# Performance work log

Measured on AMD Instinct MI355X. Metric: run time of the kernel, lower is better.

## Reference

```python
"""Hybrid decoder layer: macaron SwiGLU FFN -> parallel gated token mixers (LongNet-style dilated sliding-window attention with T5 relative bias  ||  S5 diagonal complex state-space layer + GLU) -> macaron SwiGLU FFN -> final RMSNorm.

Inputs:  x (BATCH, SEQ, D_MODEL) float32, plus per-layer weights stacked on a leading DEPTH axis
         and one T5 relative-bias table (N_BUCKETS, N_ATTN_HEADS) shared by all layers.
Output:  (BATCH, SEQ, D_MODEL).
All token mixing is causal: position t only reads positions <= t.
"""
import math
import jax, jax.numpy as jnp
from jax import lax

D_MODEL = 1024
BATCH = 4
SEQ = 8192
DEPTH = 1

HEAD_DIM = 64
HEADS_PER_GROUP = 4
DILATED_GROUPS = ((128, 1), (512, 4), (2048, 16))
N_ATTN_GROUPS = len(DILATED_GROUPS)
N_ATTN_HEADS = N_ATTN_GROUPS * HEADS_PER_GROUP
ATTN_WIDTH = N_ATTN_HEADS * HEAD_DIM
ATTN_OUT_WIDTH = HEADS_PER_GROUP * HEAD_DIM
BLOCK = 128
N_BUCKETS = 32
MAX_DISTANCE = 2048
NEG_INF = -1e30
SSM_GROUP = 16
SSM_WIDTH = 512
SSM_GROUPS = SSM_WIDTH // SSM_GROUP
SSM_STATE = 64
DT_MIN = 1e-3
DT_MAX = 1e-1
D_FF = 2816
EPS = 1e-6
IN_WIDTH = 3 * ATTN_WIDTH + SSM_WIDTH + 2 * D_MODEL


def rms_norm(x, g):
    xf = x.astype(jnp.float32)
    y = xf * lax.rsqrt(jnp.mean(xf * xf, axis=-1, keepdims=True) + EPS)
    return (y * g.astype(jnp.float32)).astype(x.dtype)


def swiglu(h, w_gate, w_up, w_down):
    return (jax.nn.silu(h @ w_gate) * (h @ w_up)) @ w_down


def t5_bucket(dist):
    """Causal T5 bucket of a non-negative token distance (int32 array)."""
    max_exact = N_BUCKETS // 2
    d = jnp.maximum(dist, 1).astype(jnp.float32)
    large = max_exact + (jnp.log(d / max_exact) / math.log(MAX_DISTANCE / max_exact)
                         * (N_BUCKETS - max_exact)).astype(jnp.int32)
    large = jnp.minimum(large, N_BUCKETS - 1)
    return jnp.where(dist < max_exact, dist, large)


def dilated_group_attention(q, k, v, bias_table_g, window, dilation):
    """q,k,v: (B, L, H, Dh), q pre-scaled. Query t attends to t, t-d, t-2d, ... t-window.
    Keys are gathered by stride: the sequence is split into `dilation` residue subsequences,
    on each of which the pattern is a causal band of window//dilation steps, evaluated on
    128-query blocks against (previous block, current block).
    Returns o (B, L, H, Dh) float32 and log softmax-denominator lse (B, L, H)."""
    B, L, H, Dh = q.shape
    M = L // dilation
    n_steps = window // dilation
    nb = -(-M // BLOCK)
    Mp = nb * BLOCK

    def to_sub(t):
        t = t.reshape(B, M, dilation, H, Dh).transpose(0, 2, 1, 3, 4).reshape(B * dilation, M, H, Dh)
        t = jnp.pad(t, ((0, 0), (0, Mp - M), (0, 0), (0, 0)))
        return t.reshape(B * dilation, nb, BLOCK, H, Dh)

    def with_prev(t):
        prev = jnp.pad(t, ((0, 0), (1, 0), (0, 0), (0, 0), (0, 0)))[:, :-1]
        return jnp.concatenate([prev, t], axis=2)

    qs = to_sub(q).astype(jnp.float32)
    kb = with_prev(to_sub(k)).astype(jnp.float32)
    vb = with_prev(to_sub(v)).astype(jnp.float32)

    qi = jnp.arange(BLOCK)[:, None]
    kj = jnp.arange(2 * BLOCK)[None, :]
    steps = qi + BLOCK - kj
    band = (steps >= 0) & (steps <= n_steps)
    first_ok = (jnp.arange(nb)[:, None] > 0) | (kj >= BLOCK)
    mask = band[None] & first_ok[:, None, :]
    bucket = t5_bucket(jnp.maximum(steps, 0) * dilation)
    bias = bias_table_g.astype(jnp.float32)[bucket].transpose(2, 0, 1)

    logits = jnp.einsum('bnqhd,bnkhd->bhnqk', qs, kb) + bias[None, :, None]
    logits = jnp.where(mask[None, None], logits, NEG_INF)
    m = jnp.max(logits, axis=-1, keepdims=True)
    p = jnp.exp(logits - m)
    denom = jnp.sum(p, axis=-1)
    o = jnp.einsum('bhnqk,bnkhd->bnqhd', p, vb) / denom.transpose(0, 2, 3, 1)[..., None]
    lse = m[..., 0] + jnp.log(denom)

    o = o.reshape(B * dilation, Mp, H, Dh)[:, :M]
    o = o.reshape(B, dilation, M, H, Dh).transpose(0, 2, 1, 3, 4).reshape(B, L, H, Dh)
    lse = lse.transpose(0, 2, 3, 1).reshape(B * dilation, Mp, H)[:, :M]
    lse = lse.reshape(B, dilation, M, H).transpose(0, 2, 1, 3).reshape(B, L, H)
    return o, lse


def s5_mixer(u, a_re, a_im, log_dt, b_re, b_im, c_re, c_im, d_skip):
    """u: (B, L, SSM_WIDTH). Each group of 16 channels drives one 64-dim complex diagonal
    state (MIMO), ZOH discretised with a per-group step; y = Re(C s) + D u."""
    B, L, _ = u.shape
    uf = u.astype(jnp.float32).reshape(B, L, SSM_GROUPS, SSM_GROUP)
    lam_re = a_re.astype(jnp.float32)
    lam_im = a_im.astype(jnp.float32)
    dt = jnp.exp(log_dt.astype(jnp.float32))[:, None]
    mag = jnp.exp(lam_re * dt)
    ab_re = mag * jnp.cos(lam_im * dt)
    ab_im = mag * jnp.sin(lam_im * dt)
    den = lam_re * lam_re + lam_im * lam_im
    xr = ab_re - 1.0
    coef_re = (xr * lam_re + ab_im * lam_im) / den
    coef_im = (ab_im * lam_re - xr * lam_im) / den
    br = b_re.astype(jnp.float32)
    bi = b_im.astype(jnp.float32)
    bb_re = coef_re[..., None] * br - coef_im[..., None] * bi
    bb_im = coef_re[..., None] * bi + coef_im[..., None] * br
    bu_re = jnp.einsum('gnc,blgc->lbgn', bb_re, uf)
    bu_im = jnp.einsum('gnc,blgc->lbgn', bb_im, uf)
    a_seq_re = jnp.broadcast_to(ab_re[None, None], (L, 1, SSM_GROUPS, SSM_STATE))
    a_seq_im = jnp.broadcast_to(ab_im[None, None], (L, 1, SSM_GROUPS, SSM_STATE))

    def combine(left, right):
        al_re, al_im, bl_re, bl_im = left
        ar_re, ar_im, brr, bri = right
        return (al_re * ar_re - al_im * ar_im,
                al_re * ar_im + al_im * ar_re,
                ar_re * bl_re - ar_im * bl_im + brr,
                ar_re * bl_im + ar_im * bl_re + bri)

    _, _, s_re, s_im = lax.associative_scan(combine, (a_seq_re, a_seq_im, bu_re, bu_im), axis=0)
    y = (jnp.einsum('gcn,lbgn->blgc', c_re.astype(jnp.float32), s_re)
         - jnp.einsum('gcn,lbgn->blgc', c_im.astype(jnp.float32), s_im)
         + d_skip.astype(jnp.float32).reshape(SSM_GROUPS, SSM_GROUP) * uf)
    return y.reshape(B, L, SSM_WIDTH).astype(u.dtype)


def setup_inputs(seed: int = 0) -> dict:
    key = jax.random.key(seed)
    ks = iter(jax.random.split(key, 32))
    f32 = jnp.float32

    def nrm(shape, scale):
        return jax.random.normal(next(ks), shape, f32) * scale

    def gain(shape):
        return 1.0 + 0.05 * jax.random.normal(next(ks), shape, f32)

    L_ = DEPTH
    n_idx = jnp.arange(SSM_STATE, dtype=f32)
    return {
        "x": jax.random.normal(next(ks), (BATCH, SEQ, D_MODEL), f32),
        "ffn1_norm": gain((L_, D_MODEL)),
        "ffn1_w_gate": nrm((L_, D_MODEL, D_FF), D_MODEL ** -0.5),
        "ffn1_w_up": nrm((L_, D_MODEL, D_FF), D_MODEL ** -0.5),
        "ffn1_w_down": nrm((L_, D_FF, D_MODEL), D_FF ** -0.5),
        "mix_norm": gain((L_, D_MODEL)),
        "w_in": nrm((L_, D_MODEL, IN_WIDTH), D_MODEL ** -0.5),
        "gate_bias": nrm((L_, 2 * D_MODEL), 0.1),
        "rel_bias_table": nrm((N_BUCKETS, N_ATTN_HEADS), 0.5),
        "ssm_a_re": -0.5 + nrm((L_, SSM_GROUPS, SSM_STATE), 0.01),
        "ssm_a_im": math.pi * n_idx + nrm((L_, SSM_GROUPS, SSM_STATE), 0.01),
        "ssm_log_dt": jax.random.uniform(next(ks), (L_, SSM_GROUPS), f32,
                                         math.log(DT_MIN), math.log(DT_MAX)),
        "ssm_b_re": nrm((L_, SSM_GROUPS, SSM_STATE, SSM_GROUP), (2 * SSM_GROUP) ** -0.5),
        "ssm_b_im": nrm((L_, SSM_GROUPS, SSM_STATE, SSM_GROUP), (2 * SSM_GROUP) ** -0.5),
        "ssm_c_re": nrm((L_, SSM_GROUPS, SSM_GROUP, SSM_STATE), (2 * SSM_STATE) ** -0.5),
        "ssm_c_im": nrm((L_, SSM_GROUPS, SSM_GROUP, SSM_STATE), (2 * SSM_STATE) ** -0.5),
        "ssm_d": nrm((L_, SSM_WIDTH), 1.0),
        "ssm_w_glu": nrm((L_, SSM_WIDTH, 2 * SSM_WIDTH), SSM_WIDTH ** -0.5),
        "w_attn_branch": nrm((L_, ATTN_OUT_WIDTH, D_MODEL), ATTN_OUT_WIDTH ** -0.5),
        "w_ssm_branch": nrm((L_, SSM_WIDTH, D_MODEL), SSM_WIDTH ** -0.5),
        "w_out": nrm((L_, D_MODEL, D_MODEL), D_MODEL ** -0.5),
        "ffn2_norm": gain((L_, D_MODEL)),
        "ffn2_w_gate": nrm((L_, D_MODEL, D_FF), D_MODEL ** -0.5),
        "ffn2_w_up": nrm((L_, D_MODEL, D_FF), D_MODEL ** -0.5),
        "ffn2_w_down": nrm((L_, D_FF, D_MODEL), D_FF ** -0.5),
        "final_norm": gain((D_MODEL,)),
    }


def reference(x, ffn1_norm, ffn1_w_gate, ffn1_w_up, ffn1_w_down, mix_norm, w_in, gate_bias,
              rel_bias_table, ssm_a_re, ssm_a_im, ssm_log_dt, ssm_b_re, ssm_b_im, ssm_c_re,
              ssm_c_im, ssm_d, ssm_w_glu, w_attn_branch, w_ssm_branch, w_out, ffn2_norm,
              ffn2_w_gate, ffn2_w_up, ffn2_w_down, final_norm):
    B, L, _ = x.shape
    scale = HEAD_DIM ** -0.5
    for l in range(DEPTH):
        x = x + 0.5 * swiglu(rms_norm(x, ffn1_norm[l]), ffn1_w_gate[l], ffn1_w_up[l], ffn1_w_down[l])

        h = rms_norm(x, mix_norm[l])
        z = h @ w_in[l]
        c0 = ATTN_WIDTH
        q = z[..., :c0].reshape(B, L, N_ATTN_HEADS, HEAD_DIM) * scale
        k = z[..., c0:2 * c0].reshape(B, L, N_ATTN_HEADS, HEAD_DIM)
        v = z[..., 2 * c0:3 * c0].reshape(B, L, N_ATTN_HEADS, HEAD_DIM)
        c1 = 3 * c0
        u = z[..., c1:c1 + SSM_WIDTH]
        c2 = c1 + SSM_WIDTH
        g_attn = jax.nn.sigmoid(z[..., c2:c2 + D_MODEL] + gate_bias[l, :D_MODEL])
        g_ssm = jax.nn.sigmoid(z[..., c2 + D_MODEL:] + gate_bias[l, D_MODEL:])

        outs, lses = [], []
        for g, (window, dilation) in enumerate(DILATED_GROUPS):
            hs = slice(g * HEADS_PER_GROUP, (g + 1) * HEADS_PER_GROUP)
            o_g, lse_g = dilated_group_attention(q[:, :, hs], k[:, :, hs], v[:, :, hs],
                                                 rel_bias_table[:, hs], window, dilation)
            outs.append(o_g)
            lses.append(lse_g)
        o_stack = jnp.stack(outs, axis=2)
        w_grp = jax.nn.softmax(jnp.stack(lses, axis=2), axis=2)
        o_attn = jnp.sum(w_grp[..., None] * o_stack, axis=2).reshape(B, L, ATTN_OUT_WIDTH)
        y_attn = o_attn.astype(x.dtype) @ w_attn_branch[l]

        y_s = jax.nn.gelu(s5_mixer(u, ssm_a_re[l], ssm_a_im[l], ssm_log_dt[l], ssm_b_re[l],
                                   ssm_b_im[l], ssm_c_re[l], ssm_c_im[l], ssm_d[l]))
        glu = y_s @ ssm_w_glu[l]
        y_s = glu[..., :SSM_WIDTH] * jax.nn.sigmoid(glu[..., SSM_WIDTH:])
        y_ssm = y_s @ w_ssm_branch[l]

        x = x + (g_attn * y_attn + g_ssm * y_ssm) @ w_out[l]

        x = x + 0.5 * swiglu(rms_norm(x, ffn2_norm[l]), ffn2_w_gate[l], ffn2_w_up[l], ffn2_w_down[l])
    return rms_norm(x, final_norm)
```

## Files before the change

kernel.hip:

```cpp
#include <hip/hip_runtime.h>
#include <hip/hip_cooperative_groups.h>
#include <cstdio>
#include <cstdint>
#include <cmath>
namespace cg = cooperative_groups;
#ifndef ONE_LAUNCH
#define ONE_LAUNCH 1
#endif
namespace pg8 {
#define PG8_LAS __attribute__((address_space(3)))
typedef unsigned short bf16_t;
typedef short bf16x8 __attribute__((ext_vector_type(8)));
typedef float f32x4 __attribute__((ext_vector_type(4)));
typedef unsigned u32x4 __attribute__((ext_vector_type(4)));
constexpr int BM = 256, BK = 64, HALF = 128, HTB = HALF * BK * 2  , STAGE_BYTES = 8 * HTB, NXCD = 8, WGM = 8;

__host__ __device__ __forceinline__ int lds_byte(int r, int c) { const int st = (r >> 4) * 2 + (c >> 5), rr = r & 15, cc = c & 31, ob = rr * 64 + cc * 2; return st * 1024 + (ob ^ (((ob >> 9) & 1) << 5)); }
__host__ __device__ __forceinline__ void stage_rc(int b, int& R, int& C) { const int st = b / 1024, sb = b % 1024, swz = sb ^ (((sb >> 9) & 1) << 5); R = (st >> 1) * 16 + swz / 64; C = (st & 1) * 32 + (swz % 64) / 2; }
__host__ __device__ __forceinline__ int perm32(int rho) { const int n = rho >> 4, i = rho & 15; return 8 * (i >> 2) + 4 * n + (i & 3); }

struct Unit { int pm, pn; };
struct Gemm { const bf16_t* A; const bf16_t* Bt; int M, N, K, lda, ldb, mtpg; size_t bgs; };

struct StaticOrder {
// ... 35 lines not shown
                f32x4 o[2];
#pragma unroll
                for (int n = 0; n < 2; ++n) { const f32x4 g = acc[ai][0][m][n] * rs, up = acc[ai][1][m][n] * rs; o[n] = g * sigm4(g) * up; }
                *(u32x4*)(O + (size_t)row * ldo + col0) = pack8(o[0], o[1]);
            }
    }
};
struct EpiResid {
    static constexpr bool PERM = true, AFTER_DRAIN = false;
    const float* base; float* out; bf16_t* xb; float* ss; float alpha;
    __device__ __forceinline__ void operator()(const f32x4 (&acc)[2][2][4][2], const Unit& u, int wr, int wc, int fr, int fq) const {
        const int col0 = u.pn * BM + wc * 32 + 8 * fq;
#pragma unroll
        for (int ai = 0; ai < 2; ++ai)
#pragma unroll
            for (int m = 0; m < 4; ++m) {
                const int row = u.pm * BM + ai * HALF + wr * 64 + m * 16 + fr; float sq = 0.f;
#pragma unroll
                for (int bj = 0; bj < 2; ++bj) {
                    const size_t off = (size_t)row * DM + col0 + bj * HALF;
                    const f32x4 b0 = *(const f32x4*)(base + off), b1 = *(const f32x4*)(base + off + 4);
                    const f32x4 x0 = b0 + acc[ai][bj][m][0] * alpha, x1 = b1 + acc[ai][bj][m][1] * alpha;
                    *(f32x4*)(out + off) = x0; *(f32x4*)(out + off + 4) = x1;
                    if (xb) *(u32x4*)(xb + off) = pack8(x0, x1);
                    sq += (x0[0] * x0[0] + x0[1] * x0[1]) + (x0[2] * x0[2] + x0[3] * x0[3]) + (x1[0] * x1[0] + x1[1] * x1[1]) + (x1[2] * x1[2] + x1[3] * x1[3]);
                }
                if (ss) { sq += __shfl_xor(sq, 16); sq += __shfl_xor(sq, 32); if (fq == 0) unsafeAtomicAdd(ss + row, sq); }
                asm volatile("" ::: "memory");
            }
    }
};
struct EpiZ {
    static constexpr bool PERM = true, AFTER_DRAIN = false;
    bf16_t *Q, *K, *Vt, *U, *G; const float* ss; const float* gbias;
    __device__ __forceinline__ void operator()(const f32x4 (&acc)[2][2][4][2], const Unit& u, int wr, int wc, int fr, int fq) const {
        const int pn = u.pn;
#pragma unroll
        for (int ai = 0; ai < 2; ++ai)
#pragma unroll
            for (int m = 0; m < 4; ++m) {
                const int row = u.pm * BM + ai * HALF + wr * 64 + m * 16 + fr; const float rs = row_rs(ss, row);
                const int b = row >> 13, tt = row & (SEQL - 1);
#pragma unroll
                for (int bj = 0; bj < 2; ++bj) {
                    f32x4 z0 = acc[ai][bj][m][0] * rs, z1 = acc[ai][bj][m][1] * rs;
                    const int ct = bj * HALF + wc * 32 + 8 * fq;
                    if (pn < 9) {
                        const int seg = pn / 3, cs = (pn - seg * 3) * BM + ct, h = cs >> 6, dd0 = cs & 63, sh = 2 * (h >> 2);
                        const int tp = ((tt & ((1 << sh) - 1)) << (13 - sh)) + (tt >> sh);
                        const size_t bh = (size_t)(b * 12 + h);
                        if (seg == 0) { z0 = z0 * 0.125f; z1 = z1 * 0.125f; *(u32x4*)(Q + (bh * SEQL + tp) * 64 + dd0) = pack8(z0, z1); }
                        else if (seg == 1) { *(u32x4*)(K + (bh * SEQL + tp) * 64 + dd0) = pack8(z0, z1); }
                        else { const u32x4 w = pack8(z0, z1); bf16_t* vp = Vt + (bh * 64 + dd0) * SEQL + tp;
                            vp[0 * SEQL] = (bf16_t)(w.x & 0xffffu); vp[1 * SEQL] = (bf16_t)(w.x >> 16); vp[2 * SEQL] = (bf16_t)(w.y & 0xffffu); vp[3 * SEQL] = (bf16_t)(w.y >> 16);
                            vp[4 * SEQL] = (bf16_t)(w.z & 0xffffu); vp[5 * SEQL] = (bf16_t)(w.z >> 16); vp[6 * SEQL] = (bf16_t)(w.w & 0xffffu); vp[7 * SEQL] = (bf16_t)(w.w >> 16); }
                    } else if (pn < 11) {
                        const int cu = (pn - 9) * BM + ct, gg = cu >> 4;
                        *(u32x4*)(U + ((size_t)(gg * 1024 + b * 256 + (tt >> 5)) * 640 + (tt & 31) * 16 + (cu & 15))) = pack8(z0, z1);
                    } else {
                        const int cg_ = (pn - 11) * BM + ct;
                        const f32x4 g0 = *(const f32x4*)(gbias + cg_), g1 = *(const f32x4*)(gbias + cg_ + 4);
                        z0 = sigm4(z0 + g0); z1 = sigm4(z1 + g1);
                        *(u32x4*)(G + (size_t)row * 2048 + cg_) = pack8(z0, z1);
                    }
                }
            }
    }
};
struct EpiGateMul {
    static constexpr bool PERM = true, AFTER_DRAIN = false;
    bf16_t* O; const bf16_t* Gt;
    __device__ __forceinline__ void operator()(const f32x4 (&acc)[2][2][4][2], const Unit& u, int wr, int wc, int fr, int fq) const {
        const int col0 = u.pn * BM + wc * 32 + 8 * fq;
#pragma unroll
        for (int ai = 0; ai < 2; ++ai)
#pragma unroll
            for (int m = 0; m < 4; ++m) {
                const int row = u.pm * BM + ai * HALF + wr * 64 + m * 16 + fr;
#pragma unroll
                for (int bj = 0; bj < 2; ++bj) {
                    const int c = col0 + bj * HALF; f32x4 g0, g1; unpack8(*(const u32x4*)(Gt + (size_t)row * 2048 + c), g0, g1);
                    *(u32x4*)(O + (size_t)row * DM + c) = pack8(acc[ai][bj][m][0] * g0, acc[ai][bj][m][1] * g1);
                }
                asm volatile("" ::: "memory");
            }
    }
};
struct EpiGlu {
// ... 164 lines not shown
        if constexpr (!Epi::AFTER_DRAIN) { E(acc, cur, wr, wc, fr, fq); S.done(cur); }
        if (!has_next) break;
#pragma unroll
        for (int a = 0; a < 2; ++a)
#pragma unroll
            for (int b = 0; b < 2; ++b)
#pragma unroll
                for (int m = 0; m < 4; ++m)
#pragma unroll
                    for (int n = 0; n < 2; ++n) acc[a][b][m][n] = (f32x4){0.f, 0.f, 0.f, 0.f};
        cur = nxt; cA = nA; cB = nB; ++ui;
        if constexpr (ALIGN_EPI) { if (wr == 1) PG8_BAR; }
    }
    PG8_WAIT_V(0);
    if constexpr (!ALIGN_EPI) { if (wr == 0) PG8_BAR; }
    PG8_BAR;
    if constexpr (Epi::AFTER_DRAIN) { E.fused(acc, cur, wr, wc, fr, fq, lds, wid, lane); S.done(cur); }
#undef PG8_SA
#undef PG8_SB
#undef PG8_STAGE
#undef PG8_LDA
#undef PG8_LDB
#undef PG8_MMA
#undef PG8_WAIT_V
#undef PG8_WAIT_L
#undef PG8_BAR
#undef PG8_SCHED
}
}

using pg8::bf16_t; using pg8::bf16x8; using pg8::f32x4; using pg8::u32x4;
typedef float f32x2 __attribute__((ext_vector_type(2)));
typedef unsigned u32x2 __attribute__((ext_vector_type(2)));
#define LAS __attribute__((address_space(3)))
constexpr int NWAVES = 8, NTHREADS = 512;
constexpr int T = 32768, D = 1024, L = 8192, NB = 4, FF = 2816, INW = 4864, NH = 12;
constexpr float EPS = 1e-6f;
constexpr int LDS_BYTES = 147456;
constexpr int N_PHASES = 13;

constexpr size_t MiB = 1u << 20, KiB = 1u << 10;
constexpr size_t WS_SS1 = 0, WS_SS2 = 128 * KiB, WS_SS3 = 256 * KiB, WS_SSD = 384 * KiB;
constexpr size_t WS_BBAR = 576 * KiB;
constexpr size_t WS_LUT = 832 * KiB;
constexpr size_t WS_BAR = 848 * KiB;
constexpr size_t WS_APOW = 896 * KiB;
constexpr size_t WS_WGU1 = 2 * MiB, WS_WD1 = 13 * MiB, WS_WIN = WS_WD1 + 5632 * KiB, WS_WA = WS_WIN + 9728 * KiB, WS_WGLU = WS_WA + 512 * KiB,
                 WS_WS = WS_WGLU + 1 * MiB, WS_WOUT = WS_WS + 1 * MiB, WS_WGU2 = WS_WOUT + 2 * MiB, WS_WD2 = WS_WGU2 + 11 * MiB, WS_WEND = WS_WD2 + 5632 * KiB;
static_assert(WS_WEND <= 50 * MiB && WS_APOW + 32 * 64 * 66 * 4 <= 2 * MiB, "weights / control region");
constexpr size_t WS_XB = 50 * MiB;
constexpr size_t WS_OC = WS_XB, WS_YG = WS_XB + 16 * MiB, WS_X = WS_XB + 48 * MiB;
constexpr size_t WS_RA = 114 * MiB;
constexpr size_t WS_A1 = WS_RA, WS_Q = WS_RA, WS_K = WS_RA + 48 * MiB, WS_VT = WS_RA + 96 * MiB, WS_BTX = WS_RA + 144 * MiB, WS_BTY = WS_RA + 152 * MiB;
constexpr size_t WS_M1 = WS_RA, WS_YS = WS_RA + 64 * MiB, WS_MG = WS_RA + 96 * MiB;
constexpr size_t WS_G = 290 * MiB;
constexpr size_t WS_OG = 418 * MiB, WS_LSE = 466 * MiB, WS_AY = 468 * MiB, WS_END = 508 * MiB;
constexpr int CN = 32, AYP = 640;
constexpr size_t BAR_ZERO_BYTES = 16 * KiB;
#define XB_TMO      128
#define XB_XCNT(j)  (256  + 64 * (j))
#define XB_XSUB(j)  (1280 + 64 * (j))
#define XB_XGEN(j)  (2304 + 64 * (j))
#define XB_TOP      3328
#define XB_TOPGEN   3392
#define XCD_BAR_WORDS 3456
#define XB_SPIN_CAP (1u << 18)
// ... 39 lines not shown
        const unsigned old = xb_add(&bar[XB_XSUB(b.x)], 1u);
        const unsigned gen = old / nloc;
        if (old + 1u == (gen + 1u) * nloc) {
            __builtin_amdgcn_fence(__ATOMIC_RELEASE, "agent");
            asm volatile("s_waitcnt vmcnt(0)" ::: "memory");
            const unsigned og = xb_add(&bar[XB_TOP], 1u);
            const unsigned tg = og / nx;
            if (og + 1u == (tg + 1u) * nx) xb_add(&bar[XB_TOPGEN], 1u);
            else XB_SPIN(xb_ld(&bar[XB_TOPGEN]) == tg, bar);
            __builtin_amdgcn_fence(__ATOMIC_ACQUIRE, "agent");
            xb_add(&bar[XB_XGEN(b.x)], 1u);
            asm volatile("s_waitcnt vmcnt(0)" ::: "memory");
        } else {
            XB_SPIN(xb_ld(&bar[XB_XGEN(b.x)]) == gen, bar);
            __builtin_amdgcn_fence(__ATOMIC_ACQUIRE, "agent");
            asm volatile("s_waitcnt vmcnt(0)" ::: "memory");
        }
    }
    __syncthreads();
}

struct Params { const float* in[26]; float* out; unsigned char* ws; int ph_lo, ph_hi; unsigned char bk[3][136]; };

__device__ __forceinline__ float wave_sum(float v) {
#pragma unroll
    for (int o = 1; o < 64; o <<= 1) v += __shfl_xor(v, o);
    return v;
}
__device__ __forceinline__ unsigned f2bf(float f) { unsigned u = __builtin_bit_cast(unsigned, f); return (u + 0x7fffu + ((u >> 16) & 1u)) >> 16; }
__device__ __forceinline__ unsigned pk2(float lo, float hi) { return f2bf(lo) | (f2bf(hi) << 16); }
#define LDS_WAIT() asm volatile("s_waitcnt lgkmcnt(0)" ::: "memory")

__device__ __forceinline__ void transpose_item(const float* W, int K, int N, bf16_t* WT, int k0, int n0, int rowbase, const float* gain, LAS float* scr, int lane) {
#pragma unroll 8
    for (int i = 0; i < 32; ++i) { const int kk = 2 * i + (lane >> 5); float v = W[(size_t)(k0 + kk) * N + n0 + (lane & 31)]; if (gain) v *= gain[k0 + kk]; scr[kk * 33 + (lane & 31)] = v; }
    LDS_WAIT();
    const int c = lane & 7;
#pragma unroll
    for (int j = 0; j < 4; ++j) { const int n = (lane >> 3) + 8 * j; const LAS float* s = scr + (8 * c) * 33 + n;
        u32x4 o; o.x = pk2(s[0 * 33], s[1 * 33]); o.y = pk2(s[2 * 33], s[3 * 33]); o.z = pk2(s[4 * 33], s[5 * 33]); o.w = pk2(s[6 * 33], s[7 * 33]);
        *(u32x4*)(WT + (size_t)(rowbase + n) * K + k0 + 8 * c) = o; }
    LDS_WAIT();
}
__device__ __forceinline__ int tdesc_row(int mode, int N, int n0) {
    if (mode == 0) return n0;
    if (mode == 1) return (n0 >> 7) * 256 + (n0 & 127);
    if (mode == 2) return (n0 >> 7) * 256 + 128 + (n0 & 127);
    const int half = N >> 1; const int j = n0 < half ? n0 : n0 - half; return (j >> 7) * 256 + (n0 < half ? 0 : 128) + (j & 127);
}

__device__ __forceinline__ float gelu_tanh(float x) {
    const float u = 0.7978845608028654f * (x + 0.044715f * x * x * x);
    const float e = __expf(2.f * u);
    const float th = 1.f - 2.f * __builtin_amdgcn_rcpf(e + 1.f);
    return 0.5f * x * (1.f + th);
}

__device__ __forceinline__ pg8::Gemm mk_gemm(const bf16_t* A, const bf16_t* Bt, int M, int N, int K) { return pg8::Gemm{A, Bt, M, N, K, K, K, 1 << 30, (size_t)0}; }

__global__ void __launch_bounds__(NTHREADS, 2) fwd_kernel(Params P) {
    extern __shared__ __attribute__((aligned(16))) unsigned char lds_raw[];
    LAS unsigned char* lds = (LAS unsigned char*)lds_raw;
    const int tid = threadIdx.x, lane = tid & 63, wave = __builtin_amdgcn_readfirstlane(tid >> 6);
    const int G = gridDim.x, bid = blockIdx.x;
    const int gw = bid * NWAVES + wave, NGW = G * NWAVES;
    unsigned char* ws = P.ws;
    float* ss1 = (float*)(ws + WS_SS1); float* ss2 = (float*)(ws + WS_SS2); float* ss3 = (float*)(ws + WS_SS3);
    float* bbar = (float*)(ws + WS_BBAR); float* lutg = (float*)(ws + WS_LUT); float* apow = (float*)(ws + WS_APOW);
    bf16_t* Wgu1 = (bf16_t*)(ws + WS_WGU1); bf16_t* Wd1 = (bf16_t*)(ws + WS_WD1); bf16_t* Win = (bf16_t*)(ws + WS_WIN); bf16_t* Wa = (bf16_t*)(ws + WS_WA);
    bf16_t* Wglu = (bf16_t*)(ws + WS_WGLU); bf16_t* Wsb = (bf16_t*)(ws + WS_WS); bf16_t* Wout = (bf16_t*)(ws + WS_WOUT); bf16_t* Wgu2 = (bf16_t*)(ws + WS_WGU2); bf16_t* Wd2 = (bf16_t*)(ws + WS_WD2);
    bf16_t* XB = (bf16_t*)(ws + WS_XB); bf16_t* Oc = (bf16_t*)(ws + WS_OC); bf16_t* Yg = (bf16_t*)(ws + WS_YG); float* Xs = (float*)(ws + WS_X);
    bf16_t* A1 = (bf16_t*)(ws + WS_A1); bf16_t* Qp = (bf16_t*)(ws + WS_Q); bf16_t* Kp = (bf16_t*)(ws + WS_K); bf16_t* Vtp = (bf16_t*)(ws + WS_VT);
    bf16_t* BtX = (bf16_t*)(ws + WS_BTX); bf16_t* BtY = (bf16_t*)(ws + WS_BTY); bf16_t* AY = (bf16_t*)(ws + WS_AY);
    bf16_t* M1 = (bf16_t*)(ws + WS_M1); bf16_t* Ys = (bf16_t*)(ws + WS_YS); bf16_t* MG = (bf16_t*)(ws + WS_MG);
    bf16_t* Gt = (bf16_t*)(ws + WS_G); bf16_t* Og = (bf16_t*)(ws + WS_OG); float* LSE = (float*)(ws + WS_LSE);
    const float* x = P.in[0];
    float* dumF = (float*)(ws + WS_G); bf16_t* dumB = (bf16_t*)(ws + WS_M1); float* ssd = (float*)(ws + WS_SSD);
    float* out = P.out;
    const int lo = P.ph_lo, hi = P.ph_hi;
    volatile LAS unsigned* misc = (volatile LAS unsigned*)(lds + 131072 + 64);
    if (tid < 2) misc[tid] = 0u;
    __syncthreads();
    XcdBarrier bar; bar.bar = (unsigned*)(ws + WS_BAR); bar.x = 0; bar.st = nullptr;
    if (hi - lo > 1) bar = xcd_barrier_post((unsigned*)(ws + WS_BAR), misc);
#ifndef REPEAT_PH
#define REPEAT_PH (-1)
#endif
#ifndef REPEAT_N
#define REPEAT_N 1
#endif
#define REPS(k) (((k) == REPEAT_PH) ? 1 + REPEAT_N : 1)
#ifndef PHMASK
#define PHMASK 0xFFFF
#endif
#define IN_PH(k) ((((PHMASK) >> (k)) & 1) && lo <= (k) && (k) < hi)
#define SEAM(k) do { if (IN_PH(k) && IN_PH((k) + 1)) { if ((k) == 0) cg::this_grid().sync(); else xcd_barrier(bar); } } while (0)

    if (IN_PH(0)) for (int rep = 0; rep < REPS(0); ++rep) {
        LAS float* scr = (LAS float*)(lds + wave * 16384);
        int itbase = 0;
#define DO_MAT(Wp, Kd, Nd, WTp, MODE, GAIN) do { const int nblk = (Nd) / 32, nit = ((Kd) / 64) * nblk; const int first = (gw - (itbase % NGW) + NGW) % NGW; \
            for (int it = first; it < nit; it += NGW) { const int kb = it / nblk, nb = it % nblk; transpose_item((Wp), (Kd), (Nd), (WTp), 64 * kb, 32 * nb, tdesc_row((MODE), (Nd), 32 * nb), (GAIN), scr, lane); } \
            itbase += nit; } while (0)
        DO_MAT(P.in[2], D, FF, Wgu1, 1, (const float*)nullptr); DO_MAT(P.in[3], D, FF, Wgu1, 2, (const float*)nullptr); DO_MAT(P.in[4], FF, D, Wd1, 0, (const float*)nullptr);
        DO_MAT(P.in[6], D, INW, Win, 0, P.in[5]); DO_MAT(P.in[18], 256, D, Wa, 0, (const float*)nullptr); DO_MAT(P.in[17], 512, D, Wglu, 3, (const float*)nullptr);
        DO_MAT(P.in[19], 512, D, Wsb, 0, (const float*)nullptr); DO_MAT(P.in[20], D, D, Wout, 0, (const float*)nullptr);
        DO_MAT(P.in[22], D, FF, Wgu2, 1, P.in[21]); DO_MAT(P.in[23], D, FF, Wgu2, 2, P.in[21]); DO_MAT(P.in[24], FF, D, Wd2, 0, (const float*)nullptr);
#undef DO_MAT
        { const float* g1 = P.in[1];
          for (int r = gw; r < T; r += NGW) {
            const f32x4* xr = (const f32x4*)(x + (size_t)r * D) + lane; f32x4 v[4]; float s = 0.f;
#pragma unroll
            for (int j = 0; j < 4; ++j) { v[j] = xr[64 * j]; s += (v[j][0] * v[j][0] + v[j][1] * v[j][1]) + (v[j][2] * v[j][2] + v[j][3] * v[j][3]); }
            const float rinv = 1.0f / sqrtf(wave_sum(s) * (1.0f / D) + EPS);
            u32x2* o8 = (u32x2*)(XB + (size_t)r * D) + lane;
#pragma unroll
            for (int j = 0; j < 4; ++j) { const f32x4 gg = ((const f32x4*)g1)[lane + 64 * j]; u32x2 w; w.x = pk2(v[j][0] * rinv * gg[0], v[j][1] * rinv * gg[1]); w.y = pk2(v[j][2] * rinv * gg[2], v[j][3] * rinv * gg[3]); o8[64 * j] = w; }
          } }
        for (int i = bid * NTHREADS + tid; i < 3 * T; i += G * NTHREADS) ((float*)(ws + WS_SS1))[i] = 0.f;
        for (int i = bid * NTHREADS + tid; i < 32 * 64; i += G * NTHREADS) {
            const int g = i >> 6;
            const float dt = expf(P.in[11][g]), lre = P.in[9][i], lim = P.in[10][i];
            const float zr = lre * dt, zi = lim * dt, em1 = expm1f(zr), mag = em1 + 1.0f, cz = cosf(zi), sz = sinf(zi), sh = sinf(0.5f * zi);
            const float abim = mag * sz;
            const float xr = em1 * cz - 2.0f * sh * sh;
            const float den = lre * lre + lim * lim;
            const float cre = (xr * lre + abim * lim) / den, cim = (abim * lre - xr * lim) / den;
            for (int p = 0; p <= 32; ++p) { const float mp = expf(zr * (float)p), ang = zi * (float)p; apow[(size_t)i * 66 + 2 * p] = mp * cosf(ang); apow[(size_t)i * 66 + 2 * p + 1] = mp * sinf(ang); }
            for (int c = 0; c < 16; ++c) { const float br = P.in[12][i * 16 + c], bi = P.in[13][i * 16 + c];
                bbar[i * 32 + c] = cre * br - cim * bi; bbar[i * 32 + 16 + c] = cre * bi + cim * br; }
        }
        for (int i = bid * NTHREADS + tid; i < 12 * 132; i += G * NTHREADS) { const int h = i / 132, s = i % 132; lutg[i] = (s <= 128) ? P.in[8][(int)P.bk[h >> 2][s] * 12 + h] : 0.f; }
    }
    SEAM(0);

    if (IN_PH(1)) for (int rep = 0; rep < REPS(1); ++rep) {
        const pg8::Gemm g = mk_gemm(XB, Wgu1, T, 2 * FF, D); pg8::StaticOrder S; S.init(T, 2 * FF, G, bid);
        pg8::EpiSwiglu E{A1, FF, nullptr};
        pg8::gemm_phase<pg8::EpiSwiglu, pg8::StaticOrder, true, true>(lds, g, S, E);
    }
    SEAM(1);
    if (IN_PH(2)) for (int rep = 0; rep < REPS(2); ++rep) {
        const pg8::Gemm g = mk_gemm(A1, Wd1, T, D, FF); pg8::StaticOrder S; S.init(T, D, G, bid);
        pg8::EpiResid E{x, rep ? dumF : out, XB, rep ? ssd : ss1, 0.5f};
        pg8::gemm_phase<pg8::EpiResid, pg8::StaticOrder, true, true>(lds, g, S, E);
    }
    SEAM(2);
    if (IN_PH(3)) for (int rep = 0; rep < REPS(3); ++rep) {
        const float* cre_g = P.in[14]; const float* cim_g = P.in[15]; const float* dsk = P.in[16];
        for (int i = bid * NTHREADS + tid; i < 32 * 64 * 32; i += G * NTHREADS) {
            const int ip = i & 31, gn = i >> 5, g = gn >> 6, n = gn & 63;
            const float wr_ = apow[(size_t)gn * 66 + 2 * (31 - ip)], wi_ = apow[(size_t)gn * 66 + 2 * (31 - ip) + 1];
            f32x4 br[4], bi[4];
#pragma unroll
            for (int q = 0; q < 4; ++q) { br[q] = *(const f32x4*)(bbar + gn * 32 + 4 * q); bi[q] = *(const f32x4*)(bbar + gn * 32 + 16 + 4 * q); }
            bf16_t* r0 = BtX + ((size_t)(g * 256 + 2 * n) * 512 + ip * 16);
            *(u32x4*)(r0) = pg8::pack8(br[0] * wr_ - bi[0] * wi_, br[1] * wr_ - bi[1] * wi_); *(u32x4*)(r0 + 8) = pg8::pack8(br[2] * wr_ - bi[2] * wi_, br[3] * wr_ - bi[3] * wi_);
            *(u32x4*)(r0 + 512) = pg8::pack8(bi[0] * wr_ + br[0] * wi_, bi[1] * wr_ + br[1] * wi_); *(u32x4*)(r0 + 512 + 8) = pg8::pack8(bi[2] * wr_ + br[2] * wi_, bi[3] * wr_ + br[3] * wi_);
        }
        for (int i = bid * NTHREADS + tid; i < 32 * 128 * 64; i += G * NTHREADS) { const int g = i >> 13, r = (i >> 6) & 127, c8 = i & 63; *(u32x4*)(BtX + ((size_t)(g * 256 + 128 + r) * 512 + c8 * 8)) = (u32x4){0u, 0u, 0u, 0u}; }
        for (int i = bid * NTHREADS + tid; i < 32 * 512 * 64; i += G * NTHREADS) {
            const int n = i & 63, row = (i >> 6) & 511, g = i >> 15, ii = row >> 4, co = row & 15;
            const float wr_ = apow[(size_t)(g * 64 + n) * 66 + 2 * (ii + 1)], wi_ = apow[(size_t)(g * 64 + n) * 66 + 2 * (ii + 1) + 1];
            const float cr = cre_g[(g * 16 + co) * 64 + n], ci = cim_g[(g * 16 + co) * 64 + n];
            *(unsigned*)(BtY + ((size_t)(g * 512 + row) * AYP + 512 + 2 * n)) = pg8::cvt_pk_bf16(cr * wr_ - ci * wi_, -(cr * wi_ + ci * wr_));
        }
        for (int it = gw; it < 32 * 63; it += NGW) {
            const int g = it / 63, tau = it - g * 63 - 31, ci = lane & 15, coq = lane >> 4;
            float kv[4] = {0.f, 0.f, 0.f, 0.f};
            if (tau >= 0) {
#pragma unroll 4
                for (int n = 0; n < 64; ++n) {
                    const int gn = g * 64 + n;
                    const float wr_ = apow[(size_t)gn * 66 + 2 * tau], wi_ = apow[(size_t)gn * 66 + 2 * tau + 1];
                    const float br = bbar[gn * 32 + ci], bi = bbar[gn * 32 + 16 + ci];
                    const float tr = wr_ * br - wi_ * bi, ti = wr_ * bi + wi_ * br;
#pragma unroll
                    for (int j = 0; j < 4; ++j) { const int co = coq + 4 * j; kv[j] += cre_g[(g * 16 + co) * 64 + n] * tr - cim_g[(g * 16 + co) * 64 + n] * ti; }
                }
                if (tau == 0) {
#pragma unroll
                    for (int j = 0; j < 4; ++j) if (coq + 4 * j == ci) kv[j] += dsk[16 * g + ci];
                }
            }
            const int at = tau < 0 ? -tau : tau;
#pragma unroll
            for (int j = 0; j < 4; ++j) {
                const bf16_t hv = (bf16_t)f2bf(kv[j]); const int co = coq + 4 * j;
                for (int q = 0; q < 32 - at; ++q) { const int ii = tau >= 0 ? q + tau : q, ip = tau >= 0 ? q : q + at; BtY[(size_t)(g * 512 + ii * 16 + co) * AYP + ip * 16 + ci] = hv; }
            }
        }
        const pg8::Gemm g = mk_gemm(XB, Win, T, INW, D); pg8::StaticOrder S; S.init(T, INW, G, bid);
        pg8::EpiZ E{Qp, Kp, Vtp, AY, Gt, ss1, P.in[7]};
        pg8::gemm_phase<pg8::EpiZ, pg8::StaticOrder, true, true>(lds, g, S, E);
    }
    SEAM(3);
    if (IN_PH(4)) for (int rep = 0; rep < REPS(4); ++rep) {
        { const pg8::Gemm g{AY, BtX, T, 256, 512, AYP, 512, 4, (size_t)256 * 512 * 2}; pg8::StaticOrder S; S.init(T, 256, G, bid);
          pg8::EpiX E{Xs};
          pg8::gemm_phase<pg8::EpiX, pg8::StaticOrder, true, true>(lds, g, S, E); }
        __syncthreads();
        constexpr int AT_K = 6400, AT_V = AT_K + 32768;
        LAS float* lut = (LAS float*)lds;
        for (int i = tid; i < 12 * 132; i += NTHREADS) lut[i] = lutg[i];
        const int fr = lane & 15, fq = lane >> 4;
        constexpr int NU = NB * NH * 64;
        u32x4 kreg[4], vreg[4]; bf16x8 qreg[2];
#define AT_DECODE(bu_) const int bh = (bu_) >> 6, blk = (bu_) & 63, b = bh / NH, h = bh - b * NH, g = h >> 2, sh = 2 * g, lm = 13 - sh; \
        const int tq0 = blk * 128, r = tq0 >> lm, mb = tq0 & ((1 << lm) - 1), rbase = r << lm; \
        const bf16_t* Qb = Qp + (size_t)bh * L * 64; const bf16_t* Kb = Kp + (size_t)bh * L * 64; const bf16_t* Vb = Vtp + (size_t)bh * 64 * L;
#define AT_ISSUE(bu_) do { AT_DECODE(bu_) (void)b; (void)g; (void)sh; \
            _Pragma("unroll") for (int j = 0; j < 4; ++j) { const int c = tid + 512 * j, key = c >> 3, part = c & 7; \
                kreg[j] = (mb > 0 || key >= 128) ? *(const u32x4*)(Kb + (size_t)(rbase + mb - 128 + key) * 64 + part * 8) : (u32x4){0u, 0u, 0u, 0u}; } \
            _Pragma("unroll") for (int j = 0; j < 4; ++j) { const int c = tid + 512 * j, d = c >> 5, part = c & 31; \
                vreg[j] = (mb > 0 || part >= 16) ? *(const u32x4*)(Vb + (size_t)d * L + rbase + mb - 128 + part * 8) : (u32x4){0u, 0u, 0u, 0u}; } \
            _Pragma("unroll") for (int ks = 0; ks < 2; ++ks) qreg[ks] = *(const bf16x8*)(Qb + (size_t)(tq0 + 16 * wave + fr) * 64 + 32 * ks + 8 * fq); } while (0)
        int bu = bid;
        if (bu < NU) AT_ISSUE(bu);
        while (bu < NU) {
#pragma unroll
            for (int j = 0; j < 4; ++j) { const int c = tid + 512 * j, key = c >> 3, part = c & 7; *(LAS u32x4*)(lds + AT_K + key * 128 + ((part ^ (key & 7)) << 4)) = kreg[j]; }
#pragma unroll
            for (int j = 0; j < 4; ++j) { const int c = tid + 512 * j, d = c >> 5, part = c & 31; *(LAS u32x4*)(lds + AT_V + d * 512 + ((part ^ (d & 15)) << 4)) = vreg[j]; }
            const bf16x8 qf0 = qreg[0], qf1 = qreg[1];
            __syncthreads();
            const int nbu = bu + G;
            if (nbu < NU) AT_ISSUE(nbu);
            {
                AT_DECODE(bu) (void)Qb; (void)Kb; (void)Vb; (void)rbase;
                const int m0 = mb + 16 * wave;
                const LAS float* luth = lut + h * 132;
                float s[9][4];
#pragma unroll
                for (int kt = 1; kt <= 9; ++kt) {
                    const int kb = m0 - 144 + 16 * kt, krel = 16 * wave - 16 + 16 * kt;
                    if (kb >= 0) {
                        const int row = krel + fr;
                        const bf16x8 k0 = *(const LAS bf16x8*)(lds + AT_K + row * 128 + ((fq ^ (row & 7)) << 4));
                        const bf16x8 k1 = *(const LAS bf16x8*)(lds + AT_K + row * 128 + (((fq + 4) ^ (row & 7)) << 4));
                        f32x4 a = (f32x4){0.f, 0.f, 0.f, 0.f};
                        a = __builtin_amdgcn_mfma_f32_16x16x32_bf16(k0, qf0, a, 0, 0, 0);
                        a = __builtin_amdgcn_mfma_f32_16x16x32_bf16(k1, qf1, a, 0, 0, 0);
#pragma unroll
                        for (int i = 0; i < 4; ++i) { const int st = (m0 + fr) - (kb + 4 * fq + i); const bool ok = (st >= 0) && (st <= 128);
                            const int sc = st < 0 ? 0 : (st > 128 ? 128 : st); s[kt - 1][i] = ok ? a[i] + luth[sc] : -1e30f; }
                    } else {
#pragma unroll
                        for (int i = 0; i < 4; ++i) s[kt - 1][i] = -1e30f;
                    }
                }
                float mx = -1e30f;
#pragma unroll
                for (int kt = 0; kt < 9; ++kt)
#pragma unroll
                    for (int i = 0; i < 4; ++i) mx = fmaxf(mx, s[kt][i]);
                mx = fmaxf(mx, __shfl_xor(mx, 16)); mx = fmaxf(mx, __shfl_xor(mx, 32));
                float lsum = 0.f;
#pragma unroll
                for (int kt = 0; kt < 9; ++kt)
#pragma unroll
                    for (int i = 0; i < 4; ++i) { s[kt][i] = __expf(s[kt][i] - mx); lsum += s[kt][i]; }
                lsum += __shfl_xor(lsum, 16); lsum += __shfl_xor(lsum, 32);
                f32x4 oacc[4];
#pragma unroll
                for (int dt = 0; dt < 4; ++dt) oacc[dt] = (f32x4){0.f, 0.f, 0.f, 0.f};
#pragma unroll
                for (int kp = 0; kp < 5; ++kp) {
                    const int kb0 = m0 - 144 + 32 * kp, kb1 = kb0 + 16, krel0 = 16 * wave - 16 + 32 * kp;
                    u32x4 pw;
                    if (kp == 0) { pw.x = 0u; pw.y = 0u; } else { pw.x = pg8::cvt_pk_bf16(s[2 * kp - 1][0], s[2 * kp - 1][1]); pw.y = pg8::cvt_pk_bf16(s[2 * kp - 1][2], s[2 * kp - 1][3]); }
                    pw.z = pg8::cvt_pk_bf16(s[2 * kp][0], s[2 * kp][1]); pw.w = pg8::cvt_pk_bf16(s[2 * kp][2], s[2 * kp][3]);
                    const bf16x8 pf = __builtin_bit_cast(bf16x8, pw);
                    if (kb1 >= 0) {
                        const int u0 = (krel0 >> 2) + fq;
#pragma unroll
                        for (int dt = 0; dt < 4; ++dt) {
                            const int row = 16 * dt + fr;
                            u32x2 lo2 = (u32x2){0u, 0u};
                            if (kp > 0 && kb0 >= 0) lo2 = *(const LAS u32x2*)(lds + AT_V + row * 512 + (((u0 >> 1) ^ (row & 15)) << 4) + ((u0 & 1) << 3));
                            const u32x2 hi2 = *(const LAS u32x2*)(lds + AT_V + row * 512 + ((((u0 + 4) >> 1) ^ (row & 15)) << 4) + ((u0 & 1) << 3));
                            const u32x4 vw = (u32x4){lo2.x, lo2.y, hi2.x, hi2.y};
                            oacc[dt] = __builtin_amdgcn_mfma_f32_16x16x32_bf16(__builtin_bit_cast(bf16x8, vw), pf, oacc[dt], 0, 0, 0);
                        }
                    }
                }
                const float inv = 1.0f / lsum;
                const int tok = b * L + ((m0 + fr) << sh) + r;
                bf16_t* op = Og + ((size_t)g * T + tok) * 256 + (h & 3) * 64 + 4 * fq;
#pragma unroll
                for (int dt = 0; dt < 4; ++dt) { u32x2 w; w.x = pg8::cvt_pk_bf16(oacc[dt][0] * inv, oacc[dt][1] * inv); w.y = pg8::cvt_pk_bf16(oacc[dt][2] * inv, oacc[dt][3] * inv); *(u32x2*)(op + 16 * dt) = w; }
                if (fq == 0) LSE[((size_t)g * T + tok) * 4 + (h & 3)] = mx + __logf(lsum);
            }
            __syncthreads();
            bu = nbu;
        }
#undef AT_DECODE
#undef AT_ISSUE
        __syncthreads();
    }
    SEAM(4);
    if (IN_PH(5)) for (int rep = 0; rep < REPS(5); ++rep) {
        for (int item = bid; item < 128; item += G) {
            LAS float* ex = (LAS float*)lds;
            const int b = item >> 5, g = item & 31, gn = g * 64 + lane;
            const float a32r = apow[(size_t)gn * 66 + 64], a32i = apow[(size_t)gn * 66 + 65];
            const size_t R0 = (size_t)(g * 1024 + b * 256 + 32 * wave);
            f32x2 xv[32];
#pragma unroll
            for (int k = 0; k < 32; ++k) xv[k] = *(const f32x2*)(Xs + (R0 + k) * 128 + 2 * lane);
            float sre = 0.f, sim = 0.f;
#pragma unroll
            for (int k = 0; k < 32; ++k) { const float nr = a32r * sre - a32i * sim + xv[k][0], ni = a32r * sim + a32i * sre + xv[k][1]; sre = nr; sim = ni; }
            __syncthreads();
            ex[(wave * 64 + lane) * 2] = sre; ex[(wave * 64 + lane) * 2 + 1] = sim;
            float pr = a32r, pi = a32i;
// ... 109 lines not shown
```

Baseline: 1.975 ms.

## Store QKV row-major, gather dilated keys in attention, use transpose LDS reads

The in-projection epilogue now writes Q, K and V as plain row-major rows of width 2304, replacing the scattered permuted and transposed stores (V was written 8 scalar bf16 at stride SEQL). Attention gathers strided rows directly and reads V through ds_read_tr16 transpose loads from a key-major LDS tile. Alongside this, the weight transpose uses vector loads, the first RMSNorm processes two rows per iteration, the A-power table is parallelised across threads, and the first grid sync becomes an XCD barrier plus a conditional grid sync. The risk is less coalesced strided gathers for dilated heads and correctness of the transpose-read fragment mapping.

```diff
diff --git a/kernel.hip b/kernel.hip
--- a/kernel.hip
+++ b/kernel.hip
@@ -91,9 +91,10 @@
 };
 struct EpiZ {
     static constexpr bool PERM = true, AFTER_DRAIN = false;
-    bf16_t *Q, *K, *Vt, *U, *G; const float* ss; const float* gbias;
+    bf16_t *QKV, *U, *G; const float* ss; const float* gbias;
     __device__ __forceinline__ void operator()(const f32x4 (&acc)[2][2][4][2], const Unit& u, int wr, int wc, int fr, int fq) const {
         const int pn = u.pn;
+        const float qs = pn < 3 ? 0.125f : 1.0f;
 #pragma unroll
         for (int ai = 0; ai < 2; ++ai)
 #pragma unroll
@@ -105,14 +106,7 @@
                     f32x4 z0 = acc[ai][bj][m][0] * rs, z1 = acc[ai][bj][m][1] * rs;
                     const int ct = bj * HALF + wc * 32 + 8 * fq;
                     if (pn < 9) {
-                        const int seg = pn / 3, cs = (pn - seg * 3) * BM + ct, h = cs >> 6, dd0 = cs & 63, sh = 2 * (h >> 2);
-                        const int tp = ((tt & ((1 << sh) - 1)) << (13 - sh)) + (tt >> sh);
-                        const size_t bh = (size_t)(b * 12 + h);
-                        if (seg == 0) { z0 = z0 * 0.125f; z1 = z1 * 0.125f; *(u32x4*)(Q + (bh * SEQL + tp) * 64 + dd0) = pack8(z0, z1); }
-                        else if (seg == 1) { *(u32x4*)(K + (bh * SEQL + tp) * 64 + dd0) = pack8(z0, z1); }
-                        else { const u32x4 w = pack8(z0, z1); bf16_t* vp = Vt + (bh * 64 + dd0) * SEQL + tp;
-                            vp[0 * SEQL] = (bf16_t)(w.x & 0xffffu); vp[1 * SEQL] = (bf16_t)(w.x >> 16); vp[2 * SEQL] = (bf16_t)(w.y & 0xffffu); vp[3 * SEQL] = (bf16_t)(w.y >> 16);
-                            vp[4 * SEQL] = (bf16_t)(w.z & 0xffffu); vp[5 * SEQL] = (bf16_t)(w.z >> 16); vp[6 * SEQL] = (bf16_t)(w.w & 0xffffu); vp[7 * SEQL] = (bf16_t)(w.w >> 16); }
+                        *(u32x4*)(QKV + (size_t)row * 2304 + pn * BM + ct) = pack8(z0 * qs, z1 * qs);
                     } else if (pn < 11) {
                         const int cu = (pn - 9) * BM + ct, gg = cu >> 4;
                         *(u32x4*)(U + ((size_t)(gg * 1024 + b * 256 + (tt >> 5)) * 640 + (tt & 31) * 16 + (cu & 15))) = pack8(z0, z1);
@@ -343,6 +337,8 @@
 using pg8::bf16_t; using pg8::bf16x8; using pg8::f32x4; using pg8::u32x4;
 typedef float f32x2 __attribute__((ext_vector_type(2)));
 typedef unsigned u32x2 __attribute__((ext_vector_type(2)));
+typedef short s16x4 __attribute__((ext_vector_type(4)));
+typedef short v4i16_t __attribute__((ext_vector_type(4)));
 #define LAS __attribute__((address_space(3)))
 constexpr int NWAVES = 8, NTHREADS = 512;
 constexpr int T = 32768, D = 1024, L = 8192, NB = 4, FF = 2816, INW = 4864, NH = 12;
@@ -448,8 +444,13 @@
 #define LDS_WAIT() asm volatile("s_waitcnt lgkmcnt(0)" ::: "memory")
 
 __device__ __forceinline__ void transpose_item(const float* W, int K, int N, bf16_t* WT, int k0, int n0, int rowbase, const float* gain, LAS float* scr, int lane) {
-#pragma unroll 8
-    for (int i = 0; i < 32; ++i) { const int kk = 2 * i + (lane >> 5); float v = W[(size_t)(k0 + kk) * N + n0 + (lane & 31)]; if (gain) v *= gain[k0 + kk]; scr[kk * 33 + (lane & 31)] = v; }
+    f32x4 v[8];
+    const int kq = lane >> 3, n4 = (lane & 7) * 4;
+#pragma unroll
+    for (int i = 0; i < 8; ++i) v[i] = *(const f32x4*)(W + (size_t)(k0 + kq + 8 * i) * N + n0 + n4);
+#pragma unroll
+    for (int i = 0; i < 8; ++i) { const int kk = kq + 8 * i; const float gk = gain ? gain[k0 + kk] : 1.0f;
+        scr[kk * 33 + n4 + 0] = v[i][0] * gk; scr[kk * 33 + n4 + 1] = v[i][1] * gk; scr[kk * 33 + n4 + 2] = v[i][2] * gk; scr[kk * 33 + n4 + 3] = v[i][3] * gk; }
     LDS_WAIT();
     const int c = lane & 7;
 #pragma unroll
@@ -510,7 +511,8 @@
 #define PHMASK 0xFFFF
 #endif
 #define IN_PH(k) ((((PHMASK) >> (k)) & 1) && lo <= (k) && (k) < hi)
-#define SEAM(k) do { if (IN_PH(k) && IN_PH((k) + 1)) { if ((k) == 0) cg::this_grid().sync(); else xcd_barrier(bar); } } while (0)
+#define SEAM(k) do { if (IN_PH(k) && IN_PH((k) + 1)) { xcd_barrier(bar); } } while (0)
+    if (lo < 0) cg::this_grid().sync();
 
     if (IN_PH(0)) for (int rep = 0; rep < REPS(0); ++rep) {
         LAS float* scr = (LAS float*)(lds + wave * 16384);
@@ -524,16 +526,32 @@
         DO_MAT(P.in[22], D, FF, Wgu2, 1, P.in[21]); DO_MAT(P.in[23], D, FF, Wgu2, 2, P.in[21]); DO_MAT(P.in[24], FF, D, Wd2, 0, (const float*)nullptr);
 #undef DO_MAT
         { const float* g1 = P.in[1];
-          for (int r = gw; r < T; r += NGW) {
-            const f32x4* xr = (const f32x4*)(x + (size_t)r * D) + lane; f32x4 v[4]; float s = 0.f;
-#pragma unroll
-            for (int j = 0; j < 4; ++j) { v[j] = xr[64 * j]; s += (v[j][0] * v[j][0] + v[j][1] * v[j][1]) + (v[j][2] * v[j][2] + v[j][3] * v[j][3]); }
-            const float rinv = 1.0f / sqrtf(wave_sum(s) * (1.0f / D) + EPS);
-            u32x2* o8 = (u32x2*)(XB + (size_t)r * D) + lane;
-#pragma unroll
-            for (int j = 0; j < 4; ++j) { const f32x4 gg = ((const f32x4*)g1)[lane + 64 * j]; u32x2 w; w.x = pk2(v[j][0] * rinv * gg[0], v[j][1] * rinv * gg[1]); w.y = pk2(v[j][2] * rinv * gg[2], v[j][3] * rinv * gg[3]); o8[64 * j] = w; }
+          f32x4 gg[4];
+#pragma unroll
+          for (int j = 0; j < 4; ++j) gg[j] = ((const f32x4*)g1)[lane + 64 * j];
+          for (int r = gw; r < T; r += 2 * NGW) {
+            const int r2 = r + NGW; const bool has2 = r2 < T;
+            const f32x4* xa = (const f32x4*)(x + (size_t)r * D) + lane; const f32x4* xb_ = (const f32x4*)(x + (size_t)(has2 ? r2 : r) * D) + lane;
+            f32x4 va[4], vb[4]; float sa = 0.f, sb = 0.f;
+#pragma unroll
+            for (int j = 0; j < 4; ++j) { va[j] = xa[64 * j]; vb[j] = xb_[64 * j]; }
+#pragma unroll
+            for (int j = 0; j < 4; ++j) { sa += (va[j][0] * va[j][0] + va[j][1] * va[j][1]) + (va[j][2] * va[j][2] + va[j][3] * va[j][3]); sb += (vb[j][0] * vb[j][0] + vb[j][1] * vb[j][1]) + (vb[j][2] * vb[j][2] + vb[j][3] * vb[j][3]); }
+            const float ra = 1.0f / sqrtf(wave_sum(sa) * (1.0f / D) + EPS), rb = 1.0f / sqrtf(wave_sum(sb) * (1.0f / D) + EPS);
+            u32x2* oa = (u32x2*)(XB + (size_t)r * D) + lane; u32x2* ob = (u32x2*)(XB + (size_t)r2 * D) + lane;
+#pragma unroll
+            for (int j = 0; j < 4; ++j) { u32x2 w; w.x = pk2(va[j][0] * ra * gg[j][0], va[j][1] * ra * gg[j][1]); w.y = pk2(va[j][2] * ra * gg[j][2], va[j][3] * ra * gg[j][3]); oa[64 * j] = w; }
+            if (has2) {
+#pragma unroll
+              for (int j = 0; j < 4; ++j) { u32x2 w; w.x = pk2(vb[j][0] * rb * gg[j][0], vb[j][1] * rb * gg[j][1]); w.y = pk2(vb[j][2] * rb * gg[j][2], vb[j][3] * rb * gg[j][3]); ob[64 * j] = w; }
+            }
           } }
         for (int i = bid * NTHREADS + tid; i < 3 * T; i += G * NTHREADS) ((float*)(ws + WS_SS1))[i] = 0.f;
+        for (int i = bid * NTHREADS + tid; i < 32 * 64 * 33; i += G * NTHREADS) {
+            const int gn = i / 33, p = i - gn * 33, g = gn >> 6;
+            const float dt = expf(P.in[11][g]), zr = P.in[9][gn] * dt * (float)p, zi = P.in[10][gn] * dt * (float)p, mp = expf(zr);
+            apow[(size_t)gn * 66 + 2 * p] = mp * cosf(zi); apow[(size_t)gn * 66 + 2 * p + 1] = mp * sinf(zi);
+        }
         for (int i = bid * NTHREADS + tid; i < 32 * 64; i += G * NTHREADS) {
             const int g = i >> 6;
             const float dt = expf(P.in[11][g]), lre = P.in[9][i], lim = P.in[10][i];
@@ -542,7 +560,6 @@
             const float xr = em1 * cz - 2.0f * sh * sh;
             const float den = lre * lre + lim * lim;
             const float cre = (xr * lre + abim * lim) / den, cim = (abim * lre - xr * lim) / den;
-            for (int p = 0; p <= 32; ++p) { const float mp = expf(zr * (float)p), ang = zi * (float)p; apow[(size_t)i * 66 + 2 * p] = mp * cosf(ang); apow[(size_t)i * 66 + 2 * p + 1] = mp * sinf(ang); }
             for (int c = 0; c < 16; ++c) { const float br = P.in[12][i * 16 + c], bi = P.in[13][i * 16 + c];
                 bbar[i * 32 + c] = cre * br - cim * bi; bbar[i * 32 + 16 + c] = cre * bi + cim * br; }
         }
@@ -607,7 +624,7 @@
             }
         }
         const pg8::Gemm g = mk_gemm(XB, Win, T, INW, D); pg8::StaticOrder S; S.init(T, INW, G, bid);
-        pg8::EpiZ E{Qp, Kp, Vtp, AY, Gt, ss1, P.in[7]};
+        pg8::EpiZ E{Qp, AY, Gt, ss1, P.in[7]};
         pg8::gemm_phase<pg8::EpiZ, pg8::StaticOrder, true, true>(lds, g, S, E);
     }
     SEAM(3);
@@ -623,27 +640,26 @@
         constexpr int NU = NB * NH * 64;
         u32x4 kreg[4], vreg[4]; bf16x8 qreg[2];
 #define AT_DECODE(bu_) const int bh = (bu_) >> 6, blk = (bu_) & 63, b = bh / NH, h = bh - b * NH, g = h >> 2, sh = 2 * g, lm = 13 - sh; \
-        const int tq0 = blk * 128, r = tq0 >> lm, mb = tq0 & ((1 << lm) - 1), rbase = r << lm; \
-        const bf16_t* Qb = Qp + (size_t)bh * L * 64; const bf16_t* Kb = Kp + (size_t)bh * L * 64; const bf16_t* Vb = Vtp + (size_t)bh * 64 * L;
-#define AT_ISSUE(bu_) do { AT_DECODE(bu_) (void)b; (void)g; (void)sh; \
-            _Pragma("unroll") for (int j = 0; j < 4; ++j) { const int c = tid + 512 * j, key = c >> 3, part = c & 7; \
-                kreg[j] = (mb > 0 || key >= 128) ? *(const u32x4*)(Kb + (size_t)(rbase + mb - 128 + key) * 64 + part * 8) : (u32x4){0u, 0u, 0u, 0u}; } \
-            _Pragma("unroll") for (int j = 0; j < 4; ++j) { const int c = tid + 512 * j, d = c >> 5, part = c & 31; \
-                vreg[j] = (mb > 0 || part >= 16) ? *(const u32x4*)(Vb + (size_t)d * L + rbase + mb - 128 + part * 8) : (u32x4){0u, 0u, 0u, 0u}; } \
-            _Pragma("unroll") for (int ks = 0; ks < 2; ++ks) qreg[ks] = *(const bf16x8*)(Qb + (size_t)(tq0 + 16 * wave + fr) * 64 + 32 * ks + 8 * fq); } while (0)
+        const int tq0 = blk * 128, r = tq0 >> lm, mb = tq0 & ((1 << lm) - 1); \
+        const bf16_t* Hb = Qp + ((size_t)b * L + r) * 2304 + h * 64;
+#define AT_ISSUE(bu_) do { AT_DECODE(bu_) (void)g; \
+            _Pragma("unroll") for (int j = 0; j < 4; ++j) { const int c = tid + 512 * j, key = c >> 3, part = c & 7, mk = mb - 128 + key; \
+                if (mk >= 0) { const bf16_t* rp = Hb + ((size_t)mk << sh) * 2304 + part * 8; kreg[j] = *(const u32x4*)(rp + 768); vreg[j] = *(const u32x4*)(rp + 1536); } \
+                else { kreg[j] = (u32x4){0u, 0u, 0u, 0u}; vreg[j] = (u32x4){0u, 0u, 0u, 0u}; } } \
+            _Pragma("unroll") for (int ks = 0; ks < 2; ++ks) qreg[ks] = *(const bf16x8*)(Hb + ((size_t)(mb + 16 * wave + fr) << sh) * 2304 + 32 * ks + 8 * fq); } while (0)
         int bu = bid;
         if (bu < NU) AT_ISSUE(bu);
         while (bu < NU) {
 #pragma unroll
             for (int j = 0; j < 4; ++j) { const int c = tid + 512 * j, key = c >> 3, part = c & 7; *(LAS u32x4*)(lds + AT_K + key * 128 + ((part ^ (key & 7)) << 4)) = kreg[j]; }
 #pragma unroll
-            for (int j = 0; j < 4; ++j) { const int c = tid + 512 * j, d = c >> 5, part = c & 31; *(LAS u32x4*)(lds + AT_V + d * 512 + ((part ^ (d & 15)) << 4)) = vreg[j]; }
+            for (int j = 0; j < 4; ++j) { const int c = tid + 512 * j, key = c >> 3, part = c & 7; *(LAS u32x4*)(lds + AT_V + key * 128 + ((part ^ (key & 7)) << 4)) = vreg[j]; }
             const bf16x8 qf0 = qreg[0], qf1 = qreg[1];
             __syncthreads();
             const int nbu = bu + G;
             if (nbu < NU) AT_ISSUE(nbu);
             {
-                AT_DECODE(bu) (void)Qb; (void)Kb; (void)Vb; (void)rbase;
+                AT_DECODE(bu) (void)Hb; (void)lm;
                 const int m0 = mb + 16 * wave;
                 const LAS float* luth = lut + h * 132;
                 float s[9][4];
@@ -688,15 +704,16 @@
                     pw.z = pg8::cvt_pk_bf16(s[2 * kp][0], s[2 * kp][1]); pw.w = pg8::cvt_pk_bf16(s[2 * kp][2], s[2 * kp][3]);
                     const bf16x8 pf = __builtin_bit_cast(bf16x8, pw);
                     if (kb1 >= 0) {
-                        const int u0 = (krel0 >> 2) + fq;
+                        const int vrow = krel0 + 4 * fq + ((lane & 15) >> 2), pp = lane & 3;
 #pragma unroll
                         for (int dt = 0; dt < 4; ++dt) {
-                            const int row = 16 * dt + fr;
-                            u32x2 lo2 = (u32x2){0u, 0u};
-                            if (kp > 0 && kb0 >= 0) lo2 = *(const LAS u32x2*)(lds + AT_V + row * 512 + (((u0 >> 1) ^ (row & 15)) << 4) + ((u0 & 1) << 3));
-                            const u32x2 hi2 = *(const LAS u32x2*)(lds + AT_V + row * 512 + ((((u0 + 4) >> 1) ^ (row & 15)) << 4) + ((u0 & 1) << 3));
-                            const u32x4 vw = (u32x4){lo2.x, lo2.y, hi2.x, hi2.y};
-                            oacc[dt] = __builtin_amdgcn_mfma_f32_16x16x32_bf16(__builtin_bit_cast(bf16x8, vw), pf, oacc[dt], 0, 0, 0);
+                            const int ch = 2 * dt + (pp >> 1);
+                            s16x4 lo4 = (s16x4){0, 0, 0, 0};
+                            if (kp > 0 && kb0 >= 0) lo4 = __builtin_bit_cast(s16x4, __builtin_amdgcn_ds_read_tr16_b64_v4i16((LAS v4i16_t*)(lds + AT_V + vrow * 128 + ((ch ^ (vrow & 7)) << 4) + ((pp & 1) << 3))));
+                            const int vrow1 = vrow + 16;
+                            const s16x4 hi4 = __builtin_bit_cast(s16x4, __builtin_amdgcn_ds_read_tr16_b64_v4i16((LAS v4i16_t*)(lds + AT_V + vrow1 * 128 + ((ch ^ (vrow1 & 7)) << 4) + ((pp & 1) << 3))));
+                            const bf16x8 vf = (bf16x8){lo4[0], lo4[1], lo4[2], lo4[3], hi4[0], hi4[1], hi4[2], hi4[3]};
+                            oacc[dt] = __builtin_amdgcn_mfma_f32_16x16x32_bf16(vf, pf, oacc[dt], 0, 0, 0);
                         }
                     }
                 }
```

Measured after the change: 1.850 ms. 6.3% less time.
